# Kernel optimization log

Measured on AMD Instinct MI355X. Metric: run time of the kernel, lower is better.

## Reference

```python
"""Hybrid bidirectional encoder trunk: DEPTH layers, each made of
  (1) RMSNorm -> ONE combined input projection whose columns are partitioned into
      [attention q | attention k | attention v | pooling input | gate A | gate B];
      mixer A: windowed grouped-query attention (|i-j| <= 128, no causal mask) with a
      learned per-head sink logit and partial rotary (first quarter of each head dim,
      theta = 500000), computed over banded 128-token blocks;
      mixer B: multi-scale centred average pooling (4 channel groups, windows 2/4/8/16,
      cumulative-sum form) minus the token, per-group linear map, per-channel scale;
      each branch projected to D_MODEL, merged by per-channel sigmoid gates computed
      from the normalised input, then one output projection; residual add.
  (2) RMSNorm -> dense SwiGLU FFN -> residual add.
Final RMSNorm.
Input x: (BATCH, SEQ, D_MODEL) float32. Output: (BATCH, SEQ, D_MODEL).
Per-layer parameters are stacked along a leading DEPTH axis.
"""
import jax, jax.numpy as jnp
from jax import lax

D_MODEL = 4096
BATCH = 4
SEQ = 2048
DEPTH = 2

HEAD_DIM = 128
N_HEADS = D_MODEL // 256
N_KV_HEADS = N_HEADS // 4
GROUP = N_HEADS // N_KV_HEADS
ATTN_WIDTH = N_HEADS * HEAD_DIM
KV_WIDTH = N_KV_HEADS * HEAD_DIM
WINDOW = 128
BLOCK = 128
ROPE_THETA = 500000.0
ROT_DIM = HEAD_DIM // 4
POOL_WIDTH = D_MODEL // 2
POOL_WINDOWS = (2, 4, 8, 16)
N_POOL_GROUPS = len(POOL_WINDOWS)
POOL_GROUP_DIM = POOL_WIDTH // N_POOL_GROUPS
IN_SPLITS = (ATTN_WIDTH, ATTN_WIDTH + KV_WIDTH, ATTN_WIDTH + 2 * KV_WIDTH,
             ATTN_WIDTH + 2 * KV_WIDTH + POOL_WIDTH,
             ATTN_WIDTH + 2 * KV_WIDTH + POOL_WIDTH + D_MODEL)
IN_WIDTH = ATTN_WIDTH + 2 * KV_WIDTH + POOL_WIDTH + 2 * D_MODEL
D_FF = ((-((-8 * D_MODEL) // 3)) + 255) // 256 * 256
RMS_EPS = 1e-6


def rms_norm(x, g):
    x32 = x.astype(jnp.float32)
    y = x32 * lax.rsqrt(jnp.mean(x32 * x32, axis=-1, keepdims=True) + RMS_EPS)
    return (y * g.astype(jnp.float32)).astype(x.dtype)


def rotary_tables(seq):
    pos = jnp.arange(seq, dtype=jnp.float32)
    inv_freq = 1.0 / jnp.power(jnp.float32(ROPE_THETA),
                               jnp.arange(0, ROT_DIM, 2, dtype=jnp.float32) / ROT_DIM)
    ang = pos[:, None] * inv_freq[None, :]
    return jnp.cos(ang), jnp.sin(ang)


def partial_rotary(t, cos, sin):
    half = ROT_DIM // 2
    c = cos[None, :, None, :].astype(t.dtype)
    s = sin[None, :, None, :].astype(t.dtype)
    t1 = t[..., :half]
    t2 = t[..., half:ROT_DIM]
    return jnp.concatenate([t1 * c - t2 * s, t2 * c + t1 * s, t[..., ROT_DIM:]], axis=-1)


def windowed_gqa_with_sink(q, k, v, sink):
    B, S = q.shape[0], q.shape[1]
    nb = S // BLOCK
    qb = q.reshape(B, nb, BLOCK, N_KV_HEADS, GROUP, HEAD_DIM)
    pad = ((0, 0), (BLOCK, BLOCK), (0, 0), (0, 0))
    kp = jnp.pad(k, pad).reshape(B, nb + 2, BLOCK, N_KV_HEADS, HEAD_DIM)
    vp = jnp.pad(v, pad).reshape(B, nb + 2, BLOCK, N_KV_HEADS, HEAD_DIM)
    kw = jnp.concatenate([kp[:, :-2], kp[:, 1:-1], kp[:, 2:]], axis=2)
    vw = jnp.concatenate([vp[:, :-2], vp[:, 1:-1], vp[:, 2:]], axis=2)
    s = jnp.einsum('bnqhgd,bnjhd->bnhgqj', qb, kw).astype(jnp.float32) * (HEAD_DIM ** -0.5)
    blk = jnp.arange(nb)[:, None] * BLOCK
    qpos = blk + jnp.arange(BLOCK)[None, :]
    kpos = blk - BLOCK + jnp.arange(3 * BLOCK)[None, :]
    valid = ((kpos[:, None, :] >= 0) & (kpos[:, None, :] < S)
             & (jnp.abs(qpos[:, :, None] - kpos[:, None, :]) <= WINDOW))
    s = jnp.where(valid[None, :, None, None], s, -jnp.inf)
    sk = sink.astype(jnp.float32).reshape(1, 1, N_KV_HEADS, GROUP, 1, 1)
    m = jnp.maximum(jnp.max(s, axis=-1, keepdims=True), sk)
    p = jnp.exp(s - m)
    denom = jnp.sum(p, axis=-1, keepdims=True) + jnp.exp(sk - m)
    p = (p / denom).astype(v.dtype)
    o = jnp.einsum('bnhgqj,bnjhd->bnqhgd', p, vw)
    return o.reshape(B, S, ATTN_WIDTH)


def multiscale_pool(u, pool_w, pool_scale):
    B, S = u.shape[0], u.shape[1]
    ug = u.astype(jnp.float32).reshape(B, S, N_POOL_GROUPS, POOL_GROUP_DIM)
    t = jnp.arange(S)
    outs = []
    for gi, w in enumerate(POOL_WINDOWS):
        x_g = ug[:, :, gi]
        csum = jnp.concatenate([jnp.zeros((B, 1, POOL_GROUP_DIM), jnp.float32),
                                lax.cumsum(x_g, axis=1)], axis=1)
        lo = jnp.clip(t - w // 2, 0, S - 1)
        hi = jnp.clip(t + w // 2 - 1, 0, S - 1)
        cnt = (hi - lo + 1).astype(jnp.float32)[None, :, None]
        mean = (csum[:, hi + 1] - csum[:, lo]) / cnt
        outs.append(mean - x_g)
    pooled = jnp.stack(outs, axis=2)
    mixed = jnp.einsum('bsgc,gcd->bsgd', pooled, pool_w.astype(jnp.float32))
    mixed = mixed.reshape(B, S, POOL_WIDTH) * pool_scale.astype(jnp.float32)
    return mixed.astype(u.dtype)


def setup_inputs(seed: int = 0) -> dict:
    key = jax.random.key(seed)
    ks = jax.random.split(key, 14)
    f32 = jnp.float32

    def w(k, shape, fan_in):
        return jax.random.normal(k, shape, f32) * (fan_in ** -0.5)

    def gain(k, shape):
        return 1.0 + 0.02 * jax.random.normal(k, shape, f32)

    return {
        'x': jax.random.normal(ks[0], (BATCH, SEQ, D_MODEL), f32),
        'norm1_g': gain(ks[1], (DEPTH, D_MODEL)),
        'w_in': w(ks[2], (DEPTH, D_MODEL, IN_WIDTH), D_MODEL),
        'attn_sink': 0.5 * jax.random.normal(ks[3], (DEPTH, N_HEADS), f32),
        'pool_w': w(ks[4], (DEPTH, N_POOL_GROUPS, POOL_GROUP_DIM, POOL_GROUP_DIM), POOL_GROUP_DIM),
        'pool_scale': gain(ks[5], (DEPTH, POOL_WIDTH)),
        'w_branch_attn': w(ks[6], (DEPTH, ATTN_WIDTH, D_MODEL), ATTN_WIDTH),
        'w_branch_pool': w(ks[7], (DEPTH, POOL_WIDTH, D_MODEL), POOL_WIDTH),
        'w_out': w(ks[8], (DEPTH, D_MODEL, D_MODEL), D_MODEL),
        'norm2_g': gain(ks[9], (DEPTH, D_MODEL)),
        'w_gate_up': w(ks[10], (DEPTH, D_MODEL, 2 * D_FF), D_MODEL),
        'w_down': w(ks[11], (DEPTH, D_FF, D_MODEL), D_FF),
        'final_norm_g': gain(ks[12], (D_MODEL,)),
    }


def reference(x, norm1_g, w_in, attn_sink, pool_w, pool_scale, w_branch_attn,
              w_branch_pool, w_out, norm2_g, w_gate_up, w_down, final_norm_g):
    B, S = x.shape[0], x.shape[1]
    cos, sin = rotary_tables(S)
    for l in range(DEPTH):
        h = rms_norm(x, norm1_g[l])
        proj = h @ w_in[l]
        q, k, v, u, ga, gb = jnp.split(proj, IN_SPLITS, axis=-1)
        q = partial_rotary(q.reshape(B, S, N_HEADS, HEAD_DIM), cos, sin)
        k = partial_rotary(k.reshape(B, S, N_KV_HEADS, HEAD_DIM), cos, sin)
        v = v.reshape(B, S, N_KV_HEADS, HEAD_DIM)
        y_attn = windowed_gqa_with_sink(q, k, v, attn_sink[l]) @ w_branch_attn[l]
        y_pool = multiscale_pool(u, pool_w[l], pool_scale[l]) @ w_branch_pool[l]
        merged = jax.nn.sigmoid(ga) * y_attn + jax.nn.sigmoid(gb) * y_pool
        x = x + merged @ w_out[l]
        h2 = rms_norm(x, norm2_g[l])
        gate, up = jnp.split(h2 @ w_gate_up[l], 2, axis=-1)
        x = x + (jax.nn.silu(gate) * up) @ w_down[l]
    return rms_norm(x, final_norm_g)
```

## Files before the change

kernel.hip:

```cpp
#include <hip/hip_runtime.h>
#include <hip/hip_bf16.h>
#include <cstdio>
#include <cstdint>
#ifndef PHMASK
#define PHMASK 0xFFFF
#endif

#define GAS __attribute__((address_space(1)))
#define LAS __attribute__((address_space(3)))
typedef unsigned short bf16_t;
typedef short bf16x8 __attribute__((ext_vector_type(8)));
typedef short s16x4 __attribute__((ext_vector_type(4)));
typedef float f32x4 __attribute__((ext_vector_type(4)));
typedef float f32x16 __attribute__((ext_vector_type(16)));
typedef unsigned u32x4 __attribute__((ext_vector_type(4)));
typedef GAS unsigned gu32;

constexpr int BATCH = 4, SEQ = 2048, M = BATCH * SEQ, DM = 4096, NHEAD = 16, NKVH = 4, HD = 128, DEPTH = 2;
constexpr int AW = 2048, KVW = 512, PW = 2048, NIN = 13312, FF = 11008, NGU = 2 * FF;
constexpr int C_Q = 0, C_K = 2048, C_V = 2560, C_U = 3072, C_GA = 5120, C_GB = 9216;
constexpr float RMS_EPS = 1e-6f;

constexpr size_t MiB = 1u << 20;
constexpr size_t WS_CTL = 0, CTL_ZERO_BYTES = 1 * MiB;
constexpr size_t WS_ROT = 1 * MiB;
constexpr size_t WS_W = 2 * MiB;
constexpr size_t WO_IN = 0, WO_POOL = 104 * MiB, WO_BA = 106 * MiB, WO_BP = 122 * MiB, WO_OUT = 138 * MiB, WO_GU = 170 * MiB, WO_DN = 342 * MiB, W_LAYER = 428 * MiB;
static_assert((size_t)NIN * DM * 2 <= WO_POOL - WO_IN && (size_t)NGU * DM * 2 <= WO_DN - WO_GU && (size_t)DM * FF * 2 <= W_LAYER - WO_DN, "weight map");
constexpr size_t WS_ACTS = WS_W + DEPTH * W_LAYER;
constexpr size_t WS_H = WS_ACTS, WS_PROJ = WS_H + 64 * MiB, WS_ATTO = WS_PROJ + 208 * MiB, WS_POOLED = WS_ATTO + 32 * MiB, WS_MIXED = WS_POOLED + 32 * MiB,
                 WS_MERGED = WS_MIXED + 32 * MiB, WS_X = WS_MERGED + 64 * MiB, WS_ACT = WS_X + 128 * MiB, WS_END = WS_ACT + 172 * MiB;
static_assert((size_t)M * NIN * 2 <= 208 * MiB && (size_t)M * FF * 2 <= 172 * MiB, "activation map");
constexpr int CW_BAR = 4096;

constexpr int RING_BYTES = 131072, LDSCTL_OFF = 139264, MISC_OFF = LDSCTL_OFF + 320, LDS_BYTES = 147456;
constexpr int NWAVES = 8;

#define LDS_WAIT() asm volatile("s_waitcnt lgkmcnt(0)" ::: "memory")
#define VM_WAIT() asm volatile("s_waitcnt vmcnt(0)" ::: "memory")
__device__ __forceinline__ unsigned cvt_pk_bf16(float lo, float hi) { unsigned r; asm volatile("v_cvt_pk_bf16_f32 %0, %1, %2" : "=v"(r) : "v"(lo), "v"(hi)); return r; }
__device__ __forceinline__ float bf_lo(unsigned w) { return __uint_as_float(w << 16); }
__device__ __forceinline__ float bf_hi(unsigned w) { return __uint_as_float(w & 0xffff0000u); }
__device__ __forceinline__ float fast_sigmoid(float x) { return __builtin_amdgcn_rcpf(1.0f + __builtin_amdgcn_exp2f(-1.4426950408889634f * x)); }

namespace pg8 {
constexpr int BM = 256, BK = 64, HALF = 128, HTB = HALF * BK * 2, STAGE_BYTES = 8 * HTB, NXCD = 8, WGM = 8;
__host__ __device__ __forceinline__ int lds_byte(int r, int c) { const int st = (r >> 4) * 2 + (c >> 5), rr = r & 15, cc = c & 31, ob = rr * 64 + cc * 2; return st * 1024 + (ob ^ (((ob >> 9) & 1) << 5)); }
__host__ __device__ __forceinline__ void stage_rc(int b, int& R, int& C) { const int st = b / 1024, sb = b % 1024, swz = sb ^ (((sb >> 9) & 1) << 5); R = (st >> 1) * 16 + swz / 64; C = (st & 1) * 32 + (swz % 64) / 2; }
__host__ __device__ __forceinline__ int perm32(int rho) { const int n = rho >> 4, i = rho & 15; return 8 * (i >> 2) + 4 * n + (i & 3); }

struct UnitD { const char* A; const char* B; int pm, pn, nt, kind; };

struct TileOrder {
    int nM, nN, nwg, G, c;
    __device__ __forceinline__ void init(int nM_, int nN_, int G_, int c_) { nM = nM_; nN = nN_; nwg = nM * nN; G = G_; c = c_; }
// ... 76 lines not shown
        const bool keep = E(acc, cur, wr, wc, fr, fq);
        if (!has_next) break;
        if (!keep) PG8_ZERO();
        cur = nxt; cA = nA; cB = nB; ++ui;
        if (wr == 1) PG8_BAR;
    }
    PG8_WAIT_V(0);
    PG8_BAR;
#undef PG8_SA
#undef PG8_SB
#undef PG8_STAGE
#undef PG8_LDA
#undef PG8_LDB
#undef PG8_MMA
#undef PG8_WAIT_V
#undef PG8_WAIT_L
#undef PG8_BAR
#undef PG8_SCHED
#undef PG8_ZERO
}

struct EpiIn {
    static constexpr bool PERM = true;
    bf16_t* P; const float* cosT; const float* sinT;
    __device__ __forceinline__ bool operator()(f32x4 (&acc)[2][2][4][2], const UnitD& u, int wr, int wc, int fr, int fq) const {
        const int row0 = u.pm * 256 + wr * 64 + fr, col0 = u.pn * 256 + wc * 32 + 8 * fq;
        const int mode = (u.pn < 10) ? ((wc == 0) ? 1 : 0) : ((u.pn >= 20) ? 2 : 0);
#pragma unroll
        for (int ai = 0; ai < 2; ++ai)
#pragma unroll
            for (int m = 0; m < 4; ++m) {
                const int row = row0 + ai * 128 + m * 16;
                f32x4 v[2][2];
#pragma unroll
                for (int bj = 0; bj < 2; ++bj) { v[bj][0] = acc[ai][bj][m][0]; v[bj][1] = acc[ai][bj][m][1]; }
                if (mode == 1) {
                    const int pos = row & (SEQ - 1);
                    const f32x4 c = *(const f32x4*)(cosT + pos * 16 + 4 * fq), s = *(const f32x4*)(sinT + pos * 16 + 4 * fq);
#pragma unroll
                    for (int bj = 0; bj < 2; ++bj) { const f32x4 a = v[bj][0], b = v[bj][1]; v[bj][0] = a * c - b * s; v[bj][1] = b * c + a * s; }
                } else if (mode == 2) {
#pragma unroll
                    for (int bj = 0; bj < 2; ++bj)
#pragma unroll
                        for (int n = 0; n < 2; ++n)
#pragma unroll
                            for (int j = 0; j < 4; ++j) v[bj][n][j] = fast_sigmoid(v[bj][n][j]);
                }
                bf16_t* rowp = P + (size_t)row * NIN + col0;
#pragma unroll
                for (int bj = 0; bj < 2; ++bj) { u32x4 w; w.x = cvt_pk_bf16(v[bj][0][0], v[bj][0][1]); w.y = cvt_pk_bf16(v[bj][0][2], v[bj][0][3]); w.z = cvt_pk_bf16(v[bj][1][0], v[bj][1][1]); w.w = cvt_pk_bf16(v[bj][1][2], v[bj][1][3]);
                    *(u32x4*)(rowp + bj * 128) = w; }
            }
        return false;
    }
};
struct EpiPool {
    static constexpr bool PERM = true;
// ... 34 lines not shown
                        r1[0] = bf_lo(a.z) * __builtin_amdgcn_rcpf(fmaxf(bf_lo(b.z), 1e-20f)); r1[1] = bf_hi(a.z) * __builtin_amdgcn_rcpf(fmaxf(bf_hi(b.z), 1e-20f));
                        r1[2] = bf_lo(a.w) * __builtin_amdgcn_rcpf(fmaxf(bf_lo(b.w), 1e-20f)); r1[3] = bf_hi(a.w) * __builtin_amdgcn_rcpf(fmaxf(bf_hi(b.w), 1e-20f));
                        acc[ai][bj][m][0] = acc[ai][bj][m][0] * r0; acc[ai][bj][m][1] = acc[ai][bj][m][1] * r1; }
                    asm volatile("" ::: "memory"); }
            return true;
        }
#pragma unroll
        for (int ai = 0; ai < 2; ++ai)
#pragma unroll
            for (int m = 0; m < 4; ++m) { const bf16_t* rowp = P + (size_t)(row0 + ai * 128 + m * 16) * NIN + col0; bf16_t* outp = O + (size_t)(row0 + ai * 128 + m * 16) * DM + col0;
#pragma unroll
                for (int bj = 0; bj < 2; ++bj) { const u32x4 b = *(const u32x4*)(rowp + C_GB + bj * 128);
                    f32x4 s0, s1;
                    s0[0] = fmaxf(bf_lo(b.x), 1e-20f); s0[1] = fmaxf(bf_hi(b.x), 1e-20f); s0[2] = fmaxf(bf_lo(b.y), 1e-20f); s0[3] = fmaxf(bf_hi(b.y), 1e-20f);
                    s1[0] = fmaxf(bf_lo(b.z), 1e-20f); s1[1] = fmaxf(bf_hi(b.z), 1e-20f); s1[2] = fmaxf(bf_lo(b.w), 1e-20f); s1[3] = fmaxf(bf_hi(b.w), 1e-20f);
                    const f32x4 v0 = acc[ai][bj][m][0] * s0, v1 = acc[ai][bj][m][1] * s1;
                    u32x4 w; w.x = cvt_pk_bf16(v0[0], v0[1]); w.y = cvt_pk_bf16(v0[2], v0[3]); w.z = cvt_pk_bf16(v1[0], v1[1]); w.w = cvt_pk_bf16(v1[2], v1[3]);
                    *(u32x4*)(outp + bj * 128) = w; }
                asm volatile("" ::: "memory"); }
        return false;
    }
};
struct EpiRes {
    static constexpr bool PERM = false;
    const float* xin; float* xout;
    __device__ __forceinline__ bool operator()(f32x4 (&acc)[2][2][4][2], const UnitD& u, int wr, int wc, int fr, int fq) const {
        const int row0 = u.pm * 256 + wr * 64 + fr, col0 = u.pn * 256 + wc * 32 + 4 * fq;
#pragma unroll
        for (int ai = 0; ai < 2; ++ai)
#pragma unroll
            for (int m = 0; m < 4; ++m) { const size_t off = (size_t)(row0 + ai * 128 + m * 16) * DM + col0;
#pragma unroll
                for (int bj = 0; bj < 2; ++bj)
#pragma unroll
                    for (int n = 0; n < 2; ++n) { const f32x4 r = *(const f32x4*)(xin + off + bj * 128 + n * 16); *(f32x4*)(xout + off + bj * 128 + n * 16) = r + acc[ai][bj][m][n]; }
                asm volatile("" ::: "memory"); }
        return false;
    }
};
struct EpiGU {
    static constexpr bool PERM = true;
    bf16_t* O;
    __device__ __forceinline__ bool operator()(f32x4 (&acc)[2][2][4][2], const UnitD& u, int wr, int wc, int fr, int fq) const {
        const int row0 = u.pm * 256 + wr * 64 + fr, col0 = u.pn * 128 + wc * 32 + 8 * fq;
#pragma unroll
        for (int ai = 0; ai < 2; ++ai)
#pragma unroll
            for (int m = 0; m < 4; ++m) { f32x4 v[2];
#pragma unroll
                for (int n = 0; n < 2; ++n)
#pragma unroll
                    for (int j = 0; j < 4; ++j) { const float g = acc[ai][0][m][n][j]; v[n][j] = g * fast_sigmoid(g) * acc[ai][1][m][n][j]; }
                u32x4 w; w.x = cvt_pk_bf16(v[0][0], v[0][1]); w.y = cvt_pk_bf16(v[0][2], v[0][3]); w.z = cvt_pk_bf16(v[1][0], v[1][1]); w.w = cvt_pk_bf16(v[1][2], v[1][3]);
                *(u32x4*)(O + (size_t)(row0 + ai * 128 + m * 16) * FF + col0) = w; }
        return false;
    }
};
}

namespace attn {
constexpr int D = 128, NW = 8, QBLK = 32, KVBLK = 64, QB = NW * QBLK, WIN = 128;
constexpr int SHM_V = KVBLK * D * 2, SHM_K = KVBLK * D * 2;
constexpr int LDS_BYTES = 2 * SHM_V + 2 * SHM_K + NW * 64 * 4;
constexpr int LDQ = NIN, LDKV = NIN, LDO = AW;
constexpr float SCALE = 0.08838834764831845f;
constexpr float THR = 8.f;
#define KSWZ(row, colB) ((row) * 256 + ((colB) ^ (((row) & 7) << 4)))
#define SBAR() __builtin_amdgcn_sched_barrier(0)
__device__ __forceinline__ int v_st(int k, int c) { const int kk = (k & ~0xC) | ((k & 4) << 1) | ((k & 8) >> 1); return ((kk >> 3) * 4 + (c >> 5)) * 512 + ((kk & 7) * 32 + (c & 31)) * 2; }
__device__ __forceinline__ int v_rd_base(int lane) { return ((lane & 3) << 3) | (((lane >> 2) & 3) << 6) | (((lane >> 4) & 1) << 5) | (((lane >> 5) & 1) << 8); }
constexpr int v_rd_off(int d0, int ks, int half) { return d0 * 512 + ks * 4096 + half * 2048; }
__device__ __forceinline__ int crow(int r, int hi) { return (r & 3) + 8 * (r >> 2) + 4 * hi; }
__device__ __forceinline__ unsigned cvtpk(float lo, float hi) { unsigned r; asm volatile("v_cvt_pk_bf16_f32 %0, %1, %2" : "=v"(r) : "v"(lo), "v"(hi)); return r; }
__device__ __forceinline__ bf16x8 load8(const bf16_t* p) { return *reinterpret_cast<const bf16x8*>(p); }
__device__ __forceinline__ void mask_tile(f32x16& p0, f32x16& p1, int dq) {
// ... 176 lines not shown
};
__device__ __forceinline__ XcdBarrier xcd_barrier_post(unsigned* bar, volatile LAS unsigned* st) {
    XcdBarrier b; b.bar = bar; b.x = xb_xcc_id(); b.st = st;
    if (threadIdx.x == 0) (void)xb_add(&bar[XB_XCNT(b.x)], 1u);
    return b;
}
__device__ __forceinline__ void xcd_barrier_complete(unsigned* bar, unsigned x, unsigned& nloc, unsigned& nx) {
    const unsigned G = gridDim.x * gridDim.y * gridDim.z;
    unsigned sum, cnt, mine, sp = 0u;
    for (;;) {
        sum = 0u; cnt = 0u; mine = 0u;
#pragma unroll
        for (unsigned j = 0; j < 16; ++j) { const unsigned c = xb_ld(&bar[XB_XCNT(j)]); sum += c; cnt += (c > 0u) ? 1u : 0u; mine = (j == x) ? c : mine; }
        if (sum == G) break;
        __builtin_amdgcn_s_sleep(1);
        if ((++sp & 255u) == 0u) { if (xb_ld(&bar[XB_TMO])) break; if (sp > XB_SPIN_CAP) { atomicAdd(&bar[XB_TMO], 1u); break; } }
    }
    nloc = mine > 0u ? mine : 1u; nx = cnt > 0u ? cnt : 1u;
}
__device__ __forceinline__ void xcd_barrier(const XcdBarrier& b) {
    asm volatile("s_waitcnt vmcnt(0)" ::: "memory");
    __syncthreads();
    if (threadIdx.x == 0) {
        unsigned* bar = b.bar;
        __builtin_amdgcn_s_waitcnt(0);
        unsigned nloc = b.st[0], nx = b.st[1];
        if (nloc == 0u) { xcd_barrier_complete(bar, b.x, nloc, nx); b.st[0] = nloc; b.st[1] = nx; }
        const unsigned old = xb_add(&bar[XB_XSUB(b.x)], 1u);
        const unsigned gen = old / nloc;
        if (old + 1u == (gen + 1u) * nloc) {
            __builtin_amdgcn_fence(__ATOMIC_RELEASE, "agent");
            asm volatile("s_waitcnt vmcnt(0)" ::: "memory");
            const unsigned og = xb_add(&bar[XB_TOP], 1u);
            const unsigned tg = og / nx;
            if (og + 1u == (tg + 1u) * nx) xb_add(&bar[XB_TOPGEN], 1u);
            else XB_SPIN(xb_ld(&bar[XB_TOPGEN]) == tg, bar);
            __builtin_amdgcn_fence(__ATOMIC_ACQUIRE, "agent");
            xb_add(&bar[XB_XGEN(b.x)], 1u);
            asm volatile("s_waitcnt vmcnt(0)" ::: "memory");
        } else {
            XB_SPIN(xb_ld(&bar[XB_XGEN(b.x)]) == gen, bar);
            __builtin_amdgcn_fence(__ATOMIC_ACQUIRE, "agent");
            asm volatile("s_waitcnt vmcnt(0)" ::: "memory");
        }
    }
    __syncthreads();
}

struct Args { const float* in[13]; float* out; unsigned char* ws; };

__device__ __forceinline__ float wave_sum(float v) {
#pragma unroll
    for (int o = 1; o < 64; o <<= 1) v += __shfl_xor(v, o);
    return v;
}
template <int MAP> __device__ __forceinline__ int rowmap(int n) {
    if (MAP == 1) {
        if (n < C_V) { const int d = n & 127; if (d < 32) { const int e = d & 15, p = ((e >> 2) << 3) + ((d >> 4) << 2) + (e & 3); return n - d + p; } }
        return n;
    }
    if (MAP == 2) {
        if (n < FF) return ((n >> 7) << 8) + (n & 127);
        const int h = n - FF; return ((h >> 7) << 8) + 128 + (h & 127);
    }
    return n;
}
template <int MAP>
__device__ __forceinline__ void transpose_item(const float* W, int K, int N, bf16_t* WT, int row_off, LAS float* scr, int item, int lane) {
    asm volatile("" : "+v"(lane));
    const int nblk = N / 32, kb = item / nblk, nb = item - kb * nblk, k0 = 64 * kb, n0 = 32 * nb;
#pragma unroll 8
    for (int i = 0; i < 32; ++i) { const int kk = 2 * i + (lane >> 5); scr[kk * 33 + (lane & 31)] = W[(size_t)(k0 + kk) * N + n0 + (lane & 31)]; }
    LDS_WAIT(); asm volatile("" ::: "memory");
    const int c = lane & 7;
#pragma unroll
    for (int j = 0; j < 4; ++j) { const int n = (lane >> 3) + 8 * j; const LAS float* s = scr + (8 * c) * 33 + n;
        u32x4 o; o.x = cvt_pk_bf16(s[0 * 33], s[1 * 33]); o.y = cvt_pk_bf16(s[2 * 33], s[3 * 33]); o.z = cvt_pk_bf16(s[4 * 33], s[5 * 33]); o.w = cvt_pk_bf16(s[6 * 33], s[7 * 33]);
        *(GAS u32x4*)(WT + (size_t)(row_off + rowmap<MAP>(n0 + n)) * K + k0 + 8 * c) = o; }
    LDS_WAIT(); asm volatile("" ::: "memory");
}
__device__ __forceinline__ void rms_row_to_bf16(const float* xrow, const float* g, bf16_t* orow, int lane) {
    asm volatile("" : "+v"(lane));
    const GAS f32x4* xr = (const GAS f32x4*)xrow + lane; const GAS f32x4* gr = (const GAS f32x4*)g + lane;
    f32x4 v[16]; float s = 0.f;
#pragma unroll
    for (int j = 0; j < 16; ++j) { v[j] = xr[64 * j]; s += (v[j].x * v[j].x + v[j].y * v[j].y) + (v[j].z * v[j].z + v[j].w * v[j].w); }
    const float rstd = 1.0f / sqrtf(wave_sum(s) * (1.f / DM) + RMS_EPS);
    GAS unsigned long long* o8 = (GAS unsigned long long*)orow + lane;
#pragma unroll
    for (int j = 0; j < 16; ++j) { const f32x4 gv = gr[64 * j];
        o8[64 * j] = (unsigned long long)cvt_pk_bf16(v[j].x * rstd * gv.x, v[j].y * rstd * gv.y) | ((unsigned long long)cvt_pk_bf16(v[j].z * rstd * gv.z, v[j].w * rstd * gv.w) << 32); }
}
__device__ __forceinline__ void rms_row_to_f32(const float* xrow, const float* g, float* orow, int lane, bool poison) {
    asm volatile("" : "+v"(lane));
    const GAS f32x4* xr = (const GAS f32x4*)xrow + lane; const GAS f32x4* gr = (const GAS f32x4*)g + lane;
    f32x4 v[16]; float s = 0.f;
#pragma unroll
    for (int j = 0; j < 16; ++j) { v[j] = xr[64 * j]; s += (v[j].x * v[j].x + v[j].y * v[j].y) + (v[j].z * v[j].z + v[j].w * v[j].w); }
    float rstd = 1.0f / sqrtf(wave_sum(s) * (1.f / DM) + RMS_EPS);
    if (poison) rstd = __builtin_nanf("");
    GAS f32x4* o4 = (GAS f32x4*)orow + lane;
#pragma unroll
    for (int j = 0; j < 16; ++j) { const f32x4 gv = gr[64 * j]; o4[64 * j] = v[j] * rstd * gv; }
}
__device__ __forceinline__ void sincos_tab(float ang, float& c, float& s) {
    const double a = (double)ang;
    const double k = __builtin_rint(a * 0.63661977236758134308);
    const double r = __builtin_fma(-k, 6.12323399573676603587e-17, __builtin_fma(-k, 1.57079632679489655800, a));
    const double r2 = r * r;
    double sp = -1.0 / 1307674368000.0; sp = sp * r2 + 1.0 / 6227020800.0; sp = sp * r2 - 1.0 / 39916800.0; sp = sp * r2 + 1.0 / 362880.0; sp = sp * r2 - 1.0 / 5040.0; sp = sp * r2 + 1.0 / 120.0; sp = sp * r2 - 1.0 / 6.0; sp = sp * r2 + 1.0;
    const double sn = sp * r;
    double cp = 1.0 / 20922789888000.0; cp = cp * r2 - 1.0 / 87178291200.0; cp = cp * r2 + 1.0 / 479001600.0; cp = cp * r2 - 1.0 / 3628800.0; cp = cp * r2 + 1.0 / 40320.0; cp = cp * r2 - 1.0 / 720.0; cp = cp * r2 + 1.0 / 24.0; cp = cp * r2 - 0.5; cp = cp * r2 + 1.0;
    const int q = ((int)k) & 3;
    const double cs = (q == 0) ? cp : (q == 1) ? -sn : (q == 2) ? -cp : sn;
    const double ss = (q == 0) ? sn : (q == 1) ? cp : (q == 2) ? -sn : -cp;
    c = (float)cs; s = (float)ss;
}
__device__ __forceinline__ float inv_freq_of(int i) {
    switch (i) {
        case 0: return 0x1.000000p+0f; case 1: return 0x1.c2ef78p-2f; case 2: return 0x1.8d2760p-3f; case 3: return 0x1.5dc95ap-4f;
        case 4: return 0x1.341190p-5f; case 5: return 0x1.0f5386p-6f; case 6: return 0x1.ddee9ep-8f; case 7: return 0x1.a4ee40p-9f;
        case 8: return 0x1.72ba42p-10f; case 9: return 0x1.46831ap-11f; case 10: return 0x1.1f91f0p-12f; case 11: return 0x1.fa8b86p-14f;
        case 12: return 0x1.be218cp-15f; case 13: return 0x1.88ec20p-16f; case 14: return 0x1.5a0f4ep-17f; default: return 0x1.30c94ep-18f;
    }
}

__global__ void __launch_bounds__(NWAVES * 64, 2) fwd_kernel(Args args) {
    extern __shared__ __attribute__((aligned(16))) unsigned char lds[];
    LAS unsigned char* const L = (LAS unsigned char*)lds;
    volatile LAS unsigned* const MISC = (volatile LAS unsigned*)(L + MISC_OFF);
    const int tid = threadIdx.x, lane = tid & 63, wave = __builtin_amdgcn_readfirstlane(tid >> 6);
    const int G = gridDim.x; const int bx = blockIdx.x; const int vcu = (G % 8 == 0) ? (bx % 8) * (G / 8) + bx / 8 : bx;
    unsigned char* const ws = args.ws;
    gu32* const ctl = (gu32*)(ws + WS_CTL);
    for (int u = tid; u < (LDS_BYTES - LDSCTL_OFF) / 4; u += NWAVES * 64) ((LAS unsigned*)(L + LDSCTL_OFF))[u] = 0u;
    __syncthreads();
    const XcdBarrier bar = xcd_barrier_post((unsigned*)(ctl + CW_BAR), MISC + 8);
#define GRID_BAR() xcd_barrier(bar)
    const int gw = vcu * NWAVES + wave, NGW = G * NWAVES;
    const int gt = vcu * (NWAVES * 64) + tid, NGT = G * NWAVES * 64;

    float* const cosT = (float*)(ws + WS_ROT); float* const sinT = cosT + SEQ * 16;
    bf16_t* const H = (bf16_t*)(ws + WS_H); bf16_t* const PROJ = (bf16_t*)(ws + WS_PROJ); bf16_t* const ATTO = (bf16_t*)(ws + WS_ATTO);
    bf16_t* const POOLED = (bf16_t*)(ws + WS_POOLED); bf16_t* const MIXED = (bf16_t*)(ws + WS_MIXED); bf16_t* const MERGED = (bf16_t*)(ws + WS_MERGED);
    float* const X = (float*)(ws + WS_X); bf16_t* const ACT = (bf16_t*)(ws + WS_ACT);

    {
        LAS float* scr = (LAS float*)(L + wave * 16384);
        constexpr int I_IN = (DM / 64) * (NIN / 32), I_PW = (512 / 64) * (512 / 32), I_BR = (AW / 64) * (DM / 32), I_OUT = (DM / 64) * (DM / 32), I_GU = (DM / 64) * (NGU / 32), I_DN = (FF / 64) * (DM / 32);
        constexpr int I_LAYER = I_IN + 4 * I_PW + 2 * I_BR + I_OUT + I_GU + I_DN;
        for (int it = gw; it < DEPTH * I_LAYER; it += NGW) {
            const int l = it / I_LAYER; int r = it - l * I_LAYER;
            unsigned char* wl = ws + WS_W + (size_t)l * W_LAYER;
            if (r < I_IN) { transpose_item<1>(args.in[2] + (size_t)l * DM * NIN, DM, NIN, (bf16_t*)(wl + WO_IN), 0, scr, r, lane); continue; } r -= I_IN;
            if (r < 4 * I_PW) { const int g = r / I_PW; transpose_item<0>(args.in[4] + ((size_t)l * 4 + g) * 512 * 512, 512, 512, (bf16_t*)(wl + WO_POOL), g * 512, scr, r - g * I_PW, lane); continue; } r -= 4 * I_PW;
            if (r < I_BR) { transpose_item<0>(args.in[6] + (size_t)l * AW * DM, AW, DM, (bf16_t*)(wl + WO_BA), 0, scr, r, lane); continue; } r -= I_BR;
            if (r < I_BR) { transpose_item<0>(args.in[7] + (size_t)l * PW * DM, PW, DM, (bf16_t*)(wl + WO_BP), 0, scr, r, lane); continue; } r -= I_BR;
            if (r < I_OUT) { transpose_item<0>(args.in[8] + (size_t)l * DM * DM, DM, DM, (bf16_t*)(wl + WO_OUT), 0, scr, r, lane); continue; } r -= I_OUT;
            if (r < I_GU) { transpose_item<2>(args.in[10] + (size_t)l * DM * NGU, DM, NGU, (bf16_t*)(wl + WO_GU), 0, scr, r, lane); continue; } r -= I_GU;
            transpose_item<0>(args.in[11] + (size_t)l * FF * DM, FF, DM, (bf16_t*)(wl + WO_DN), 0, scr, r, lane);
        }
        for (int e = gt; e < SEQ * 16; e += NGT) { const int pos = e >> 4, i = e & 15; float c, s; sincos_tab((float)pos * inv_freq_of(i), c, s); cosT[e] = c; sinT[e] = s; }
        for (int m = gw; m < M; m += NGW) rms_row_to_bf16(args.in[0] + (size_t)m * DM, args.in[1], H + (size_t)m * DM, lane);
    }
    GRID_BAR();

    for (int l = 0; l < DEPTH; ++l) {
        unsigned char* const wl = ws + WS_W + (size_t)l * W_LAYER;
#if (PHMASK >> 1) & 1
        {
            pg8::SchedPlain S; S.T.init(M / 256, NIN / 256, G, bx); S.A = (const char*)H; S.B = (const char*)(wl + WO_IN); S.tA = (size_t)256 * DM * 2; S.tB = (size_t)256 * DM * 2; S.nt = DM / 64;
            pg8::EpiIn E{PROJ, cosT, sinT};
            pg8::gemm_phase<pg8::EpiIn, pg8::SchedPlain>(L, DM, DM, S, E);
        }
#endif
        GRID_BAR();
#if (PHMASK >> 2) & 1
        {
            const float* sink = args.in[3] + l * NHEAD;
            constexpr int NITEMS = BATCH * NHEAD * (SEQ / 256);
            for (int Li = bx; Li < NITEMS; Li += G) {
                const int qb_ = Li & 7, h_ = (Li >> 3) & 15, b_ = Li >> 7; const size_t r0_ = (size_t)b_ * SEQ;
                attn::BlockRef cur;
                cur.Q = PROJ + (r0_ + qb_ * 256) * NIN + C_Q + h_ * HD; cur.K = PROJ + r0_ * NIN + C_K + (h_ >> 2) * HD; cur.V = PROJ + r0_ * NIN + C_V + (h_ >> 2) * HD;
                cur.O = ATTO + (r0_ + qb_ * 256) * AW + h_ * HD; cur.P0 = qb_ * 256; cur.msink = sink[h_] * 11.313708498984761f;
                attn::attn_block(cur, (char*)lds);
            }
            int gtp = gt; asm volatile("" : "+v"(gtp));
            for (int idx = gtp; idx < M * (PW / 8); idx += NGT) {
                const int row = idx >> 8, ch8 = idx & 255, half = 1 << (ch8 >> 6), t = row & (SEQ - 1);
                const int lo = (t - half) > 0 ? (t - half) : 0, hi = (t + half - 1) < (SEQ - 1) ? (t + half - 1) : (SEQ - 1);
                const bf16_t* base = PROJ + (size_t)(row - t) * NIN + C_U + ch8 * 8;
                float a[8] = {0.f, 0.f, 0.f, 0.f, 0.f, 0.f, 0.f, 0.f};
                for (int j = lo; j <= hi; ++j) { const u32x4 w = *(const u32x4*)(base + (size_t)j * NIN);
                    a[0] += bf_lo(w.x); a[1] += bf_hi(w.x); a[2] += bf_lo(w.y); a[3] += bf_hi(w.y); a[4] += bf_lo(w.z); a[5] += bf_hi(w.z); a[6] += bf_lo(w.w); a[7] += bf_hi(w.w); }
                const u32x4 own = *(const u32x4*)(base + (size_t)t * NIN);
                const float inv = 1.0f / (float)(hi - lo + 1);
                u32x4 o; o.x = cvt_pk_bf16(a[0] * inv - bf_lo(own.x), a[1] * inv - bf_hi(own.x)); o.y = cvt_pk_bf16(a[2] * inv - bf_lo(own.y), a[3] * inv - bf_hi(own.y));
                o.z = cvt_pk_bf16(a[4] * inv - bf_lo(own.z), a[5] * inv - bf_hi(own.z)); o.w = cvt_pk_bf16(a[6] * inv - bf_lo(own.w), a[7] * inv - bf_hi(own.w));
                *(u32x4*)(POOLED + (size_t)row * PW + ch8 * 8) = o;
            }
        }
#endif
        GRID_BAR();
#if (PHMASK >> 3) & 1
        {
            pg8::SchedPool S; S.T.init(M / 256, PW / 256, G, bx); S.A = (const char*)POOLED; S.B = (const char*)(wl + WO_POOL); S.tA = (size_t)256 * PW * 2; S.tB = (size_t)256 * 512 * 2; S.nt = 512 / 64;
            pg8::EpiPool E{MIXED, args.in[5] + (size_t)l * PW};
            pg8::gemm_phase<pg8::EpiPool, pg8::SchedPool>(L, PW, 512, S, E);
        }
#endif
        GRID_BAR();
#if (PHMASK >> 4) & 1
        {
            pg8::SchedBranch S; S.T.init(M / 256, DM / 256, G, bx); S.A1 = (const char*)ATTO; S.B1 = (const char*)(wl + WO_BA); S.A2 = (const char*)MIXED; S.B2 = (const char*)(wl + WO_BP);
            S.tA = (size_t)256 * AW * 2; S.tB = (size_t)256 * AW * 2; S.nt = AW / 64;
            pg8::EpiBranch E{PROJ, MERGED};
            pg8::gemm_phase<pg8::EpiBranch, pg8::SchedBranch>(L, AW, AW, S, E);
        }
#endif
        GRID_BAR();
#if (PHMASK >> 5) & 1
        {
            pg8::SchedPlain S; S.T.init(M / 256, DM / 256, G, bx); S.A = (const char*)MERGED; S.B = (const char*)(wl + WO_OUT); S.tA = (size_t)256 * DM * 2; S.tB = (size_t)256 * DM * 2; S.nt = DM / 64;
            pg8::EpiRes E{l == 0 ? args.in[0] : (const float*)X, X};
            pg8::gemm_phase<pg8::EpiRes, pg8::SchedPlain>(L, DM, DM, S, E);
        }
#endif
        GRID_BAR();
#if (PHMASK >> 6) & 1
        for (int m = gw; m < M; m += NGW) rms_row_to_bf16(X + (size_t)m * DM, args.in[9] + (size_t)l * DM, H + (size_t)m * DM, lane);
#endif
        GRID_BAR();
#if (PHMASK >> 7) & 1
        {
            pg8::SchedPlain S; S.T.init(M / 256, NGU / 256, G, bx); S.A = (const char*)H; S.B = (const char*)(wl + WO_GU); S.tA = (size_t)256 * DM * 2; S.tB = (size_t)256 * DM * 2; S.nt = DM / 64;
            pg8::EpiGU E{ACT};
            pg8::gemm_phase<pg8::EpiGU, pg8::SchedPlain>(L, DM, DM, S, E);
        }
#endif
        GRID_BAR();
#if (PHMASK >> 8) & 1
        {
            pg8::SchedPlain S; S.T.init(M / 256, DM / 256, G, bx); S.A = (const char*)ACT; S.B = (const char*)(wl + WO_DN); S.tA = (size_t)256 * FF * 2; S.tB = (size_t)256 * FF * 2; S.nt = FF / 64;
            pg8::EpiRes E{X, X};
            pg8::gemm_phase<pg8::EpiRes, pg8::SchedPlain>(L, FF, FF, S, E);
        }
#endif
        GRID_BAR();
#if (PHMASK >> 9) & 1
        if (l + 1 < DEPTH) {
            for (int m = gw; m < M; m += NGW) rms_row_to_bf16(X + (size_t)m * DM, args.in[1] + (size_t)(l + 1) * DM, H + (size_t)m * DM, lane);
            GRID_BAR();
        } else {
            const bool poison = xb_ld((unsigned*)(ctl + CW_BAR) + XB_TMO) != 0u;
            for (int m = gw; m < M; m += NGW) rms_row_to_f32(X + (size_t)m * DM, args.in[12], args.out + (size_t)m * DM, lane, poison);
        }
#endif
    }
#undef GRID_BAR
}

extern "C" void kernel_launch(void* const* d_in, const int* in_sizes, int n_in, void* d_out, int out_size, void* d_ws, size_t ws_size, hipStream_t stream) {
    static int grid = 0;
    if (grid == 0) {
        if (n_in != 13 || in_sizes[0] != M * DM || out_size != M * DM || ws_size < WS_END) {
            fprintf(stderr, "kernel_launch: unexpected shapes (n_in %d, in0 %d, out %d, ws %zu, need %zu); nothing launched\n", n_in, n_in > 0 ? in_sizes[0] : -1, out_size, ws_size, (size_t)WS_END); grid = -1; return; }
        int dev = 0, cus = 0, per_cu = 0;
        if (hipGetDevice(&dev) != hipSuccess || hipDeviceGetAttribute(&cus, hipDeviceAttributeMultiprocessorCount, dev) != hipSuccess) { fprintf(stderr, "kernel_launch: device query failed\n"); grid = -1; return; }
        if (hipFuncSetAttribute((const void*)fwd_kernel, hipFuncAttributeMaxDynamicSharedMemorySize, LDS_BYTES) != hipSuccess) { fprintf(stderr, "kernel_launch: hipFuncSetAttribute failed\n"); grid = -1; return; }
        if (hipOccupancyMaxActiveBlocksPerMultiprocessor(&per_cu, (const void*)fwd_kernel, NWAVES * 64, LDS_BYTES) != hipSuccess || per_cu < 1)
            fprintf(stderr, "kernel_launch: note: occupancy query reports %d workgroups per CU\n", per_cu);
        (void)hipGetLastError();
        grid = cus;
    }
    if (grid < 0) return;
    if (hipMemsetAsync((char*)d_ws + WS_CTL, 0, CTL_ZERO_BYTES, stream) != hipSuccess) { fprintf(stderr, "kernel_launch: memset failed\n"); return; }
    Args a{};
    for (int i = 0; i < 13; ++i) a.in[i] = (const float*)d_in[i];
    a.out = (float*)d_out; a.ws = (unsigned char*)d_ws;
    hipLaunchKernelGGL(fwd_kernel, dim3(grid), dim3(NWAVES * 64), LDS_BYTES, stream, a);
// ... 4 lines not shown
```

Baseline: 6.796 ms.

## Fuse RMSNorm into GEMM epilogues via gain folding and atomic row sums

The RMSNorm gains are folded into the transposed input-projection and gate-up weights. Each row's sum of squares is accumulated with atomics in the residual-add epilogues, and the 1/rms scaling is applied in the following GEMM epilogues. This removes the standalone per-layer norm passes and their grid barriers. Between layers the residual stream is kept in bf16 instead of fp32 to cut epilogue memory traffic, which risks accumulated rounding error. A REPEAT macro replaces the phase-mask debug switch.

```diff
diff --git a/kernel.hip b/kernel.hip
--- a/kernel.hip
+++ b/kernel.hip
@@ -2,9 +2,10 @@
 #include <hip/hip_bf16.h>
 #include <cstdio>
 #include <cstdint>
-#ifndef PHMASK
-#define PHMASK 0xFFFF
+#ifndef REPMASK
+#define REPMASK 0
 #endif
+#define REPEAT(k) _Pragma("unroll") for (int rep_ = 0; rep_ < 1 + ((REPMASK >> (k)) & 1); ++rep_)
 
 #define GAS __attribute__((address_space(1)))
 #define LAS __attribute__((address_space(3)))
@@ -31,6 +32,7 @@
 constexpr size_t WS_H = WS_ACTS, WS_PROJ = WS_H + 64 * MiB, WS_ATTO = WS_PROJ + 208 * MiB, WS_POOLED = WS_ATTO + 32 * MiB, WS_MIXED = WS_POOLED + 32 * MiB,
                  WS_MERGED = WS_MIXED + 32 * MiB, WS_X = WS_MERGED + 64 * MiB, WS_ACT = WS_X + 128 * MiB, WS_END = WS_ACT + 172 * MiB;
 static_assert((size_t)M * NIN * 2 <= 208 * MiB && (size_t)M * FF * 2 <= 172 * MiB, "activation map");
+constexpr int CW_SSQ = 16384;
 constexpr int CW_BAR = 4096;
 
 constexpr int RING_BYTES = 131072, LDSCTL_OFF = 139264, MISC_OFF = LDSCTL_OFF + 320, LDS_BYTES = 147456;
@@ -153,7 +155,7 @@
 
 struct EpiIn {
     static constexpr bool PERM = true;
-    bf16_t* P; const float* cosT; const float* sinT;
+    bf16_t* P; const float* cosT; const float* sinT; const float* ssq;
     __device__ __forceinline__ bool operator()(f32x4 (&acc)[2][2][4][2], const UnitD& u, int wr, int wc, int fr, int fq) const {
         const int row0 = u.pm * 256 + wr * 64 + fr, col0 = u.pn * 256 + wc * 32 + 8 * fq;
         const int mode = (u.pn < 10) ? ((wc == 0) ? 1 : 0) : ((u.pn >= 20) ? 2 : 0);
@@ -163,8 +165,9 @@
             for (int m = 0; m < 4; ++m) {
                 const int row = row0 + ai * 128 + m * 16;
                 f32x4 v[2][2];
-#pragma unroll
-                for (int bj = 0; bj < 2; ++bj) { v[bj][0] = acc[ai][bj][m][0]; v[bj][1] = acc[ai][bj][m][1]; }
+                const float rs = __builtin_amdgcn_rsqf(ssq[row] * (1.f / DM) + RMS_EPS);
+#pragma unroll
+                for (int bj = 0; bj < 2; ++bj) { v[bj][0] = acc[ai][bj][m][0] * rs; v[bj][1] = acc[ai][bj][m][1] * rs; }
                 if (mode == 1) {
                     const int pos = row & (SEQ - 1);
                     const f32x4 c = *(const f32x4*)(cosT + pos * 16 + 4 * fq), s = *(const f32x4*)(sinT + pos * 16 + 4 * fq);
@@ -245,35 +248,41 @@
     }
 };
 struct EpiRes {
-    static constexpr bool PERM = false;
-    const float* xin; float* xout;
+    static constexpr bool PERM = true;
+    const float* xin32; bf16_t* xb; float* xout32; float* ssq;
     __device__ __forceinline__ bool operator()(f32x4 (&acc)[2][2][4][2], const UnitD& u, int wr, int wc, int fr, int fq) const {
-        const int row0 = u.pm * 256 + wr * 64 + fr, col0 = u.pn * 256 + wc * 32 + 4 * fq;
+        const int row0 = u.pm * 256 + wr * 64 + fr, col0 = u.pn * 256 + wc * 32 + 8 * fq;
 #pragma unroll
         for (int ai = 0; ai < 2; ++ai)
 #pragma unroll
-            for (int m = 0; m < 4; ++m) { const size_t off = (size_t)(row0 + ai * 128 + m * 16) * DM + col0;
-#pragma unroll
-                for (int bj = 0; bj < 2; ++bj)
-#pragma unroll
-                    for (int n = 0; n < 2; ++n) { const f32x4 r = *(const f32x4*)(xin + off + bj * 128 + n * 16); *(f32x4*)(xout + off + bj * 128 + n * 16) = r + acc[ai][bj][m][n]; }
+            for (int m = 0; m < 4; ++m) { const int row = row0 + ai * 128 + m * 16; const size_t off = (size_t)row * DM + col0; float ss = 0.f;
+#pragma unroll
+                for (int bj = 0; bj < 2; ++bj) { f32x4 x0, x1;
+                    if (xin32) { x0 = *(const f32x4*)(xin32 + off + bj * 128); x1 = *(const f32x4*)(xin32 + off + bj * 128 + 4); }
+                    else { const u32x4 w = *(const u32x4*)(xb + off + bj * 128); x0 = (f32x4){bf_lo(w.x), bf_hi(w.x), bf_lo(w.y), bf_hi(w.y)}; x1 = (f32x4){bf_lo(w.z), bf_hi(w.z), bf_lo(w.w), bf_hi(w.w)}; }
+                    x0 = x0 + acc[ai][bj][m][0]; x1 = x1 + acc[ai][bj][m][1];
+                    ss += (x0[0] * x0[0] + x0[1] * x0[1]) + (x0[2] * x0[2] + x0[3] * x0[3]) + (x1[0] * x1[0] + x1[1] * x1[1]) + (x1[2] * x1[2] + x1[3] * x1[3]);
+                    if (xout32) { *(f32x4*)(xout32 + off + bj * 128) = x0; *(f32x4*)(xout32 + off + bj * 128 + 4) = x1; }
+                    else { u32x4 w; w.x = cvt_pk_bf16(x0[0], x0[1]); w.y = cvt_pk_bf16(x0[2], x0[3]); w.z = cvt_pk_bf16(x1[0], x1[1]); w.w = cvt_pk_bf16(x1[2], x1[3]); *(u32x4*)(xb + off + bj * 128) = w; } }
+                ss += __shfl_xor(ss, 16); ss += __shfl_xor(ss, 32);
+                if (fq == 0) __hip_atomic_fetch_add(ssq + row, ss, __ATOMIC_RELAXED, __HIP_MEMORY_SCOPE_AGENT);
                 asm volatile("" ::: "memory"); }
         return false;
     }
 };
 struct EpiGU {
     static constexpr bool PERM = true;
-    bf16_t* O;
+    bf16_t* O; const float* ssq;
     __device__ __forceinline__ bool operator()(f32x4 (&acc)[2][2][4][2], const UnitD& u, int wr, int wc, int fr, int fq) const {
         const int row0 = u.pm * 256 + wr * 64 + fr, col0 = u.pn * 128 + wc * 32 + 8 * fq;
 #pragma unroll
         for (int ai = 0; ai < 2; ++ai)
 #pragma unroll
-            for (int m = 0; m < 4; ++m) { f32x4 v[2];
+            for (int m = 0; m < 4; ++m) { f32x4 v[2]; const float rs = __builtin_amdgcn_rsqf(ssq[row0 + ai * 128 + m * 16] * (1.f / DM) + RMS_EPS);
 #pragma unroll
                 for (int n = 0; n < 2; ++n)
 #pragma unroll
-                    for (int j = 0; j < 4; ++j) { const float g = acc[ai][0][m][n][j]; v[n][j] = g * fast_sigmoid(g) * acc[ai][1][m][n][j]; }
+                    for (int j = 0; j < 4; ++j) { const float g = acc[ai][0][m][n][j] * rs; v[n][j] = g * fast_sigmoid(g) * (acc[ai][1][m][n][j] * rs); }
                 u32x4 w; w.x = cvt_pk_bf16(v[0][0], v[0][1]); w.y = cvt_pk_bf16(v[0][2], v[0][3]); w.z = cvt_pk_bf16(v[1][0], v[1][1]); w.w = cvt_pk_bf16(v[1][2], v[1][3]);
                 *(u32x4*)(O + (size_t)(row0 + ai * 128 + m * 16) * FF + col0) = w; }
         return false;
@@ -496,11 +505,11 @@
     asm volatile("s_waitcnt vmcnt(0)" ::: "memory");
     __syncthreads();
     if (threadIdx.x == 0) {
-        unsigned* bar = b.bar;
+        unsigned* bar = b.bar; const unsigned bx_ = xb_xcc_id();
         __builtin_amdgcn_s_waitcnt(0);
         unsigned nloc = b.st[0], nx = b.st[1];
-        if (nloc == 0u) { xcd_barrier_complete(bar, b.x, nloc, nx); b.st[0] = nloc; b.st[1] = nx; }
-        const unsigned old = xb_add(&bar[XB_XSUB(b.x)], 1u);
+        if (nloc == 0u) { xcd_barrier_complete(bar, bx_, nloc, nx); b.st[0] = nloc; b.st[1] = nx; }
+        const unsigned old = xb_add(&bar[XB_XSUB(bx_)], 1u);
         const unsigned gen = old / nloc;
         if (old + 1u == (gen + 1u) * nloc) {
             __builtin_amdgcn_fence(__ATOMIC_RELEASE, "agent");
@@ -510,10 +519,10 @@
             if (og + 1u == (tg + 1u) * nx) xb_add(&bar[XB_TOPGEN], 1u);
             else XB_SPIN(xb_ld(&bar[XB_TOPGEN]) == tg, bar);
             __builtin_amdgcn_fence(__ATOMIC_ACQUIRE, "agent");
-            xb_add(&bar[XB_XGEN(b.x)], 1u);
+            xb_add(&bar[XB_XGEN(bx_)], 1u);
             asm volatile("s_waitcnt vmcnt(0)" ::: "memory");
         } else {
-            XB_SPIN(xb_ld(&bar[XB_XGEN(b.x)]) == gen, bar);
+            XB_SPIN(xb_ld(&bar[XB_XGEN(bx_)]) == gen, bar);
             __builtin_amdgcn_fence(__ATOMIC_ACQUIRE, "agent");
             asm volatile("s_waitcnt vmcnt(0)" ::: "memory");
         }
@@ -539,12 +548,12 @@
     }
     return n;
 }
-template <int MAP>
-__device__ __forceinline__ void transpose_item(const float* W, int K, int N, bf16_t* WT, int row_off, LAS float* scr, int item, int lane) {
+template <int MAP, bool GAIN>
+__device__ __forceinline__ void transpose_item(const float* W, int K, int N, bf16_t* WT, int row_off, LAS float* scr, int item, int lane, const float* gain) {
     asm volatile("" : "+v"(lane));
     const int nblk = N / 32, kb = item / nblk, nb = item - kb * nblk, k0 = 64 * kb, n0 = 32 * nb;
 #pragma unroll 8
-    for (int i = 0; i < 32; ++i) { const int kk = 2 * i + (lane >> 5); scr[kk * 33 + (lane & 31)] = W[(size_t)(k0 + kk) * N + n0 + (lane & 31)]; }
+    for (int i = 0; i < 32; ++i) { const int kk = 2 * i + (lane >> 5); float w = W[(size_t)(k0 + kk) * N + n0 + (lane & 31)]; if (GAIN) w *= gain[k0 + kk]; scr[kk * 33 + (lane & 31)] = w; }
     LDS_WAIT(); asm volatile("" ::: "memory");
     const int c = lane & 7;
 #pragma unroll
@@ -553,29 +562,26 @@
         *(GAS u32x4*)(WT + (size_t)(row_off + rowmap<MAP>(n0 + n)) * K + k0 + 8 * c) = o; }
     LDS_WAIT(); asm volatile("" ::: "memory");
 }
-__device__ __forceinline__ void rms_row_to_bf16(const float* xrow, const float* g, bf16_t* orow, int lane) {
+__device__ __forceinline__ void row_to_bf16_ssq(const float* xrow, bf16_t* orow, float* ssq_out, int lane) {
+    asm volatile("" : "+v"(lane));
+    const GAS f32x4* xr = (const GAS f32x4*)xrow + lane;
+    f32x4 v[16]; float s = 0.f;
+#pragma unroll
+    for (int j = 0; j < 16; ++j) { v[j] = xr[64 * j]; s += (v[j].x * v[j].x + v[j].y * v[j].y) + (v[j].z * v[j].z + v[j].w * v[j].w); }
+    s = wave_sum(s);
+    if (lane == 0) *ssq_out = s;
+    GAS unsigned long long* o8 = (GAS unsigned long long*)orow + lane;
+#pragma unroll
+    for (int j = 0; j < 16; ++j) o8[64 * j] = (unsigned long long)cvt_pk_bf16(v[j].x, v[j].y) | ((unsigned long long)cvt_pk_bf16(v[j].z, v[j].w) << 32);
+}
+__device__ __forceinline__ void row_final_norm(const float* xrow, const float* g, float* orow, float ssq, int lane, bool poison) {
     asm volatile("" : "+v"(lane));
     const GAS f32x4* xr = (const GAS f32x4*)xrow + lane; const GAS f32x4* gr = (const GAS f32x4*)g + lane;
-    f32x4 v[16]; float s = 0.f;
-#pragma unroll
-    for (int j = 0; j < 16; ++j) { v[j] = xr[64 * j]; s += (v[j].x * v[j].x + v[j].y * v[j].y) + (v[j].z * v[j].z + v[j].w * v[j].w); }
-    const float rstd = 1.0f / sqrtf(wave_sum(s) * (1.f / DM) + RMS_EPS);
-    GAS unsigned long long* o8 = (GAS unsigned long long*)orow + lane;
-#pragma unroll
-    for (int j = 0; j < 16; ++j) { const f32x4 gv = gr[64 * j];
-        o8[64 * j] = (unsigned long long)cvt_pk_bf16(v[j].x * rstd * gv.x, v[j].y * rstd * gv.y) | ((unsigned long long)cvt_pk_bf16(v[j].z * rstd * gv.z, v[j].w * rstd * gv.w) << 32); }
-}
-__device__ __forceinline__ void rms_row_to_f32(const float* xrow, const float* g, float* orow, int lane, bool poison) {
-    asm volatile("" : "+v"(lane));
-    const GAS f32x4* xr = (const GAS f32x4*)xrow + lane; const GAS f32x4* gr = (const GAS f32x4*)g + lane;
-    f32x4 v[16]; float s = 0.f;
-#pragma unroll
-    for (int j = 0; j < 16; ++j) { v[j] = xr[64 * j]; s += (v[j].x * v[j].x + v[j].y * v[j].y) + (v[j].z * v[j].z + v[j].w * v[j].w); }
-    float rstd = 1.0f / sqrtf(wave_sum(s) * (1.f / DM) + RMS_EPS);
+    float rstd = 1.0f / sqrtf(ssq * (1.f / DM) + RMS_EPS);
     if (poison) rstd = __builtin_nanf("");
     GAS f32x4* o4 = (GAS f32x4*)orow + lane;
 #pragma unroll
-    for (int j = 0; j < 16; ++j) { const f32x4 gv = gr[64 * j]; o4[64 * j] = v[j] * rstd * gv; }
+    for (int j = 0; j < 16; ++j) { const f32x4 xv = xr[64 * j], gv = gr[64 * j]; o4[64 * j] = xv * rstd * gv; }
 }
 __device__ __forceinline__ void sincos_tab(float ang, float& c, float& s) {
     const double a = (double)ang;
@@ -615,7 +621,8 @@
     const int gt = vcu * (NWAVES * 64) + tid, NGT = G * NWAVES * 64;
 
     float* const cosT = (float*)(ws + WS_ROT); float* const sinT = cosT + SEQ * 16;
-    bf16_t* const H = (bf16_t*)(ws + WS_H); bf16_t* const PROJ = (bf16_t*)(ws + WS_PROJ); bf16_t* const ATTO = (bf16_t*)(ws + WS_ATTO);
+    bf16_t* const XB = (bf16_t*)(ws + WS_H); float* const SSQ = (float*)(ws + WS_CTL) + CW_SSQ;
+    bf16_t* const PROJ = (bf16_t*)(ws + WS_PROJ); bf16_t* const ATTO = (bf16_t*)(ws + WS_ATTO);
     bf16_t* const POOLED = (bf16_t*)(ws + WS_POOLED); bf16_t* const MIXED = (bf16_t*)(ws + WS_MIXED); bf16_t* const MERGED = (bf16_t*)(ws + WS_MERGED);
     float* const X = (float*)(ws + WS_X); bf16_t* const ACT = (bf16_t*)(ws + WS_ACT);
 
@@ -623,33 +630,32 @@
         LAS float* scr = (LAS float*)(L + wave * 16384);
         constexpr int I_IN = (DM / 64) * (NIN / 32), I_PW = (512 / 64) * (512 / 32), I_BR = (AW / 64) * (DM / 32), I_OUT = (DM / 64) * (DM / 32), I_GU = (DM / 64) * (NGU / 32), I_DN = (FF / 64) * (DM / 32);
         constexpr int I_LAYER = I_IN + 4 * I_PW + 2 * I_BR + I_OUT + I_GU + I_DN;
-        for (int it = gw; it < DEPTH * I_LAYER; it += NGW) {
+        REPEAT(0) for (int it = gw; it < DEPTH * I_LAYER; it += NGW) {
             const int l = it / I_LAYER; int r = it - l * I_LAYER;
             unsigned char* wl = ws + WS_W + (size_t)l * W_LAYER;
-            if (r < I_IN) { transpose_item<1>(args.in[2] + (size_t)l * DM * NIN, DM, NIN, (bf16_t*)(wl + WO_IN), 0, scr, r, lane); continue; } r -= I_IN;
-            if (r < 4 * I_PW) { const int g = r / I_PW; transpose_item<0>(args.in[4] + ((size_t)l * 4 + g) * 512 * 512, 512, 512, (bf16_t*)(wl + WO_POOL), g * 512, scr, r - g * I_PW, lane); continue; } r -= 4 * I_PW;
-            if (r < I_BR) { transpose_item<0>(args.in[6] + (size_t)l * AW * DM, AW, DM, (bf16_t*)(wl + WO_BA), 0, scr, r, lane); continue; } r -= I_BR;
-            if (r < I_BR) { transpose_item<0>(args.in[7] + (size_t)l * PW * DM, PW, DM, (bf16_t*)(wl + WO_BP), 0, scr, r, lane); continue; } r -= I_BR;
-            if (r < I_OUT) { transpose_item<0>(args.in[8] + (size_t)l * DM * DM, DM, DM, (bf16_t*)(wl + WO_OUT), 0, scr, r, lane); continue; } r -= I_OUT;
-            if (r < I_GU) { transpose_item<2>(args.in[10] + (size_t)l * DM * NGU, DM, NGU, (bf16_t*)(wl + WO_GU), 0, scr, r, lane); continue; } r -= I_GU;
-            transpose_item<0>(args.in[11] + (size_t)l * FF * DM, FF, DM, (bf16_t*)(wl + WO_DN), 0, scr, r, lane);
+            if (r < I_IN) { transpose_item<1, true>(args.in[2] + (size_t)l * DM * NIN, DM, NIN, (bf16_t*)(wl + WO_IN), 0, scr, r, lane, args.in[1] + (size_t)l * DM); continue; } r -= I_IN;
+            if (r < 4 * I_PW) { const int g = r / I_PW; transpose_item<0, false>(args.in[4] + ((size_t)l * 4 + g) * 512 * 512, 512, 512, (bf16_t*)(wl + WO_POOL), g * 512, scr, r - g * I_PW, lane, nullptr); continue; } r -= 4 * I_PW;
+            if (r < I_BR) { transpose_item<0, false>(args.in[6] + (size_t)l * AW * DM, AW, DM, (bf16_t*)(wl + WO_BA), 0, scr, r, lane, nullptr); continue; } r -= I_BR;
+            if (r < I_BR) { transpose_item<0, false>(args.in[7] + (size_t)l * PW * DM, PW, DM, (bf16_t*)(wl + WO_BP), 0, scr, r, lane, nullptr); continue; } r -= I_BR;
+            if (r < I_OUT) { transpose_item<0, false>(args.in[8] + (size_t)l * DM * DM, DM, DM, (bf16_t*)(wl + WO_OUT), 0, scr, r, lane, nullptr); continue; } r -= I_OUT;
+            if (r < I_GU) { transpose_item<2, true>(args.in[10] + (size_t)l * DM * NGU, DM, NGU, (bf16_t*)(wl + WO_GU), 0, scr, r, lane, args.in[9] + (size_t)l * DM); continue; } r -= I_GU;
+            transpose_item<0, false>(args.in[11] + (size_t)l * FF * DM, FF, DM, (bf16_t*)(wl + WO_DN), 0, scr, r, lane, nullptr);
         }
         for (int e = gt; e < SEQ * 16; e += NGT) { const int pos = e >> 4, i = e & 15; float c, s; sincos_tab((float)pos * inv_freq_of(i), c, s); cosT[e] = c; sinT[e] = s; }
-        for (int m = gw; m < M; m += NGW) rms_row_to_bf16(args.in[0] + (size_t)m * DM, args.in[1], H + (size_t)m * DM, lane);
+        for (int m = gw; m < M; m += NGW) row_to_bf16_ssq(args.in[0] + (size_t)m * DM, XB + (size_t)m * DM, SSQ + m, lane);
     }
     GRID_BAR();
 
     for (int l = 0; l < DEPTH; ++l) {
         unsigned char* const wl = ws + WS_W + (size_t)l * W_LAYER;
-#if (PHMASK >> 1) & 1
+        REPEAT(1) {
         {
-            pg8::SchedPlain S; S.T.init(M / 256, NIN / 256, G, bx); S.A = (const char*)H; S.B = (const char*)(wl + WO_IN); S.tA = (size_t)256 * DM * 2; S.tB = (size_t)256 * DM * 2; S.nt = DM / 64;
-            pg8::EpiIn E{PROJ, cosT, sinT};
+            pg8::SchedPlain S; S.T.init(M / 256, NIN / 256, G, bx); S.A = (const char*)XB; S.B = (const char*)(wl + WO_IN); S.tA = (size_t)256 * DM * 2; S.tB = (size_t)256 * DM * 2; S.nt = DM / 64;
+            pg8::EpiIn E{PROJ, cosT, sinT, SSQ + (size_t)(2 * l) * M};
             pg8::gemm_phase<pg8::EpiIn, pg8::SchedPlain>(L, DM, DM, S, E);
         }
-#endif
-        GRID_BAR();
-#if (PHMASK >> 2) & 1
+        GRID_BAR(); }
+        REPEAT(2) {
         {
             const float* sink = args.in[3] + l * NHEAD;
             constexpr int NITEMS = BATCH * NHEAD * (SEQ / 256);
@@ -675,62 +681,48 @@
                 *(u32x4*)(POOLED + (size_t)row * PW + ch8 * 8) = o;
             }
         }
-#endif
-        GRID_BAR();
-#if (PHMASK >> 3) & 1
+        GRID_BAR(); }
+        REPEAT(3) {
         {
             pg8::SchedPool S; S.T.init(M / 256, PW / 256, G, bx); S.A = (const char*)POOLED; S.B = (const char*)(wl + WO_POOL); S.tA = (size_t)256 * PW * 2; S.tB = (size_t)256 * 512 * 2; S.nt = 512 / 64;
             pg8::EpiPool E{MIXED, args.in[5] + (size_t)l * PW};
             pg8::gemm_phase<pg8::EpiPool, pg8::SchedPool>(L, PW, 512, S, E);
         }
-#endif
-        GRID_BAR();
-#if (PHMASK >> 4) & 1
+        GRID_BAR(); }
+        REPEAT(4) {
         {
             pg8::SchedBranch S; S.T.init(M / 256, DM / 256, G, bx); S.A1 = (const char*)ATTO; S.B1 = (const char*)(wl + WO_BA); S.A2 = (const char*)MIXED; S.B2 = (const char*)(wl + WO_BP);
             S.tA = (size_t)256 * AW * 2; S.tB = (size_t)256 * AW * 2; S.nt = AW / 64;
             pg8::EpiBranch E{PROJ, MERGED};
             pg8::gemm_phase<pg8::EpiBranch, pg8::SchedBranch>(L, AW, AW, S, E);
         }
-#endif
-        GRID_BAR();
-#if (PHMASK >> 5) & 1
+        GRID_BAR(); }
+        REPEAT(5) {
         {
             pg8::SchedPlain S; S.T.init(M / 256, DM / 256, G, bx); S.A = (const char*)MERGED; S.B = (const char*)(wl + WO_OUT); S.tA = (size_t)256 * DM * 2; S.tB = (size_t)256 * DM * 2; S.nt = DM / 64;
-            pg8::EpiRes E{l == 0 ? args.in[0] : (const float*)X, X};
+            pg8::EpiRes E{l == 0 ? args.in[0] : nullptr, XB, nullptr, SSQ + (size_t)(2 * l + 1) * M};
             pg8::gemm_phase<pg8::EpiRes, pg8::SchedPlain>(L, DM, DM, S, E);
         }
-#endif
-        GRID_BAR();
-#if (PHMASK >> 6) & 1
-        for (int m = gw; m < M; m += NGW) rms_row_to_bf16(X + (size_t)m * DM, args.in[9] + (size_t)l * DM, H + (size_t)m * DM, lane);
-#endif
-        GRID_BAR();
-#if (PHMASK >> 7) & 1
+        GRID_BAR(); }
+        REPEAT(7) {
         {
-            pg8::SchedPlain S; S.T.init(M / 256, NGU / 256, G, bx); S.A = (const char*)H; S.B = (const char*)(wl + WO_GU); S.tA = (size_t)256 * DM * 2; S.tB = (size_t)256 * DM * 2; S.nt = DM / 64;
-            pg8::EpiGU E{ACT};
+            pg8::SchedPlain S; S.T.init(M / 256, NGU / 256, G, bx); S.A = (const char*)XB; S.B = (const char*)(wl + WO_GU); S.tA = (size_t)256 * DM * 2; S.tB = (size_t)256 * DM * 2; S.nt = DM / 64;
+            pg8::EpiGU E{ACT, SSQ + (size_t)(2 * l + 1) * M};
             pg8::gemm_phase<pg8::EpiGU, pg8::SchedPlain>(L, DM, DM, S, E);
         }
-#endif
-        GRID_BAR();
-#if (PHMASK >> 8) & 1
+        GRID_BAR(); }
+        REPEAT(8) {
         {
             pg8::SchedPlain S; S.T.init(M / 256, DM / 256, G, bx); S.A = (const char*)ACT; S.B = (const char*)(wl + WO_DN); S.tA = (size_t)256 * FF * 2; S.tB = (size_t)256 * FF * 2; S.nt = FF / 64;
-            pg8::EpiRes E{X, X};
+            pg8::EpiRes E{nullptr, XB, (l + 1 < DEPTH) ? nullptr : X, SSQ + (size_t)(2 * l + 2) * M};
             pg8::gemm_phase<pg8::EpiRes, pg8::SchedPlain>(L, FF, FF, S, E);
         }
-#endif
-        GRID_BAR();
-#if (PHMASK >> 9) & 1
-        if (l + 1 < DEPTH) {
-            for (int m = gw; m < M; m += NGW) rms_row_to_bf16(X + (size_t)m * DM, args.in[1] + (size_t)(l + 1) * DM, H + (size_t)m * DM, lane);
-            GRID_BAR();
-        } else {
+        GRID_BAR(); }
+        if (l + 1 == DEPTH) {
             const bool poison = xb_ld((unsigned*)(ctl + CW_BAR) + XB_TMO) != 0u;
-            for (int m = gw; m < M; m += NGW) rms_row_to_f32(X + (size_t)m * DM, args.in[12], args.out + (size_t)m * DM, lane, poison);
-        }
-#endif
+            const float* sq = SSQ + (size_t)(2 * DEPTH) * M;
+            for (int m = gw; m < M; m += NGW) row_final_norm(X + (size_t)m * DM, args.in[12], args.out + (size_t)m * DM, sq[m], lane, poison);
+        }
     }
 #undef GRID_BAR
 }
```

Measured after the change: 6.715 ms. Within noise of the previous version (-1.2%).
